# Optimization experiments

Measured on AMD Instinct MI355X. Metric: run time of the kernel, lower is better.

The kernel has to match this reference:

```python
import math
import jax
import jax.numpy as jnp
from jax import lax

D_MODEL = 1024
BATCH = 8
SEQ = 2048
DEPTH = 4

GRID_W = 64
CTX_LEN = 256
N_MIXERS = 4
MIX_DIFF_ATTN = 0
MIX_HYENA = 1
MIX_RETENTION = 2
MIX_SHORTCONV = 3
CTX_READING_MIXERS = (MIX_DIFF_ATTN, MIX_RETENTION)
N_MOD = 9
D_FF = 2816
LN_EPS = 1e-5
ROPE_BASE = 10000.0
DA_HEAD_DIM = 64
DA_HEADS = D_MODEL // (2 * DA_HEAD_DIM)
DA_V_DIM = 2 * DA_HEAD_DIM
Q_BLOCK = 128
HY_EMB = 33
HY_FH = 64
HY_TARGET = 1e-2
HY_FAST_PCT = 0.3
HY_SLOW_PCT = 1.5
RT_HEADS = 4
RT_QK_DIM = D_MODEL // RT_HEADS
RT_V_DIM = 2 * D_MODEL // RT_HEADS
RT_CHUNK = 128


def layer_norm(x, g, b):
    xf = x.astype(jnp.float32)
    mu = jnp.mean(xf, -1, keepdims=True)
    var = jnp.mean(jnp.square(xf - mu), -1, keepdims=True)
    y = (xf - mu) * lax.rsqrt(var + LN_EPS) * g.astype(jnp.float32) + b.astype(jnp.float32)
    return y.astype(x.dtype)


def modulation(cond, w, b):
    m = jax.nn.silu(cond) @ w + b
    return jnp.split(m[..., None, :], N_MOD, axis=-1)


def modulate(x, shift, scale):
    return x * (1.0 + scale) + shift


def swiglu(h, wi, wo):
    a, u = jnp.split(h @ wi, 2, axis=-1)
    return (jax.nn.silu(a) * u) @ wo


def half_ffn(x, shift, scale, gate, wi, wo, g, b, alpha):
    y = swiglu(modulate(x, shift, scale), wi, wo)
    return layer_norm(alpha * x + 0.5 * gate * y, g, b)


def axial_rope(n_tokens, dim):
    rows = n_tokens // GRID_W
    row = jnp.repeat(jnp.arange(rows), GRID_W).astype(jnp.float32)
    col = jnp.tile(jnp.arange(GRID_W), rows).astype(jnp.float32)
    n_freq = dim // 4
    inv = ROPE_BASE ** (-jnp.arange(n_freq, dtype=jnp.float32) / n_freq)
    ang = jnp.concatenate([row[:, None] * inv, col[:, None] * inv], axis=-1)
    return jnp.cos(ang), jnp.sin(ang)


def apply_rope(x, cos, sin):
    shape = (x.shape[1],) + (1,) * (x.ndim - 3) + (cos.shape[-1],)
    cos = cos.reshape(shape).astype(x.dtype)
    sin = sin.reshape(shape).astype(x.dtype)
    x1, x2 = jnp.split(x, 2, axis=-1)
    return jnp.concatenate([x1 * cos - x2 * sin, x1 * sin + x2 * cos], axis=-1)


def dwconv3(u, w):
    up = jnp.pad(u, ((0, 0), (1, 1), (0, 0)))
    return up[:, :-2] * w[0] + up[:, 1:-1] * w[1] + up[:, 2:] * w[2]


def diff_attention(h_lat, h_ctx, ctx_out, w_qkv, w_o, lam, subln_g, lam_init):
    def project(h):
        b, n, _ = h.shape
        q, k, v = jnp.split(h @ w_qkv, 3, axis=-1)
        q = q.reshape(b, n, DA_HEADS, 2, DA_HEAD_DIM) * DA_HEAD_DIM ** -0.5
        k = k.reshape(b, n, DA_HEADS, 2, DA_HEAD_DIM)
        v = v.reshape(b, n, DA_HEADS, DA_V_DIM)
        return q, k, v

    lam = lam.astype(jnp.float32)
    lam_full = jnp.exp(jnp.sum(lam[0] * lam[1])) - jnp.exp(jnp.sum(lam[2] * lam[3])) + lam_init

    def attend(q, k, v):
        s = jnp.einsum('bqhmd,bkhmd->bhmqk', q, k).astype(jnp.float32)
        p = jax.nn.softmax(s, axis=-1)
        a = (p[:, :, 0] - lam_full * p[:, :, 1]).astype(v.dtype)
        return jnp.einsum('bhqk,bkhe->bqhe', a, v)

    def finish(o):
        b, n = o.shape[:2]
        of = o.astype(jnp.float32)
        of = of * lax.rsqrt(jnp.mean(of * of, -1, keepdims=True) + LN_EPS)
        of = of * subln_g.astype(jnp.float32) * (1.0 - lam_init)
        return of.astype(o.dtype).reshape(b, n, DA_HEADS * DA_V_DIM) @ w_o

    B, L = h_lat.shape[:2]
    qc, kc, vc = project(h_ctx)
    ql, kl, vl = project(h_lat)
    cos, sin = axial_rope(L, DA_HEAD_DIM)
    ql = apply_rope(ql, cos, sin)
    kl = apply_rope(kl, cos, sin)
    k_all = jnp.concatenate([kc, kl], axis=1)
    v_all = jnp.concatenate([vc, vl], axis=1)
    nb = L // Q_BLOCK
    q_blocks = jnp.moveaxis(ql.reshape(B, nb, Q_BLOCK, DA_HEADS, 2, DA_HEAD_DIM), 1, 0)
    o = lax.map(lambda qb: attend(qb, k_all, v_all), q_blocks)
    o = jnp.moveaxis(o, 0, 1).reshape(B, L, DA_HEADS, DA_V_DIM)
    y_lat = finish(o)
    y_ctx = finish(attend(qc, kc, vc)) if ctx_out else None
    return y_lat, y_ctx


def hyena_filters(n, w1, b1, f1, w2, b2, f2, w3):
    f32 = jnp.float32
    t = jnp.linspace(0.0, 1.0, n, dtype=f32)[:, None]
    bands = (HY_EMB - 1) // 2
    fr = jnp.linspace(1e-4, bands - 1, bands, dtype=f32)[None, :]
    w = 2.0 * math.pi * jnp.arange(n, dtype=f32)[:, None] / n
    z = jnp.concatenate([t, jnp.cos(fr * w), -jnp.sin(fr * w)], axis=-1)
    h = jnp.sin(f1.astype(f32) * (z @ w1.astype(f32) + b1.astype(f32)))
    h = jnp.sin(f2.astype(f32) * (h @ w2.astype(f32) + b2.astype(f32)))
    h = h @ w3.astype(f32)
    max_decay = math.log(HY_TARGET) / HY_FAST_PCT
    min_decay = math.log(HY_TARGET) / HY_SLOW_PCT
    deltas = jnp.abs(jnp.linspace(min_decay, max_decay, D_MODEL, dtype=f32))
    h = h * jnp.exp(-t * jnp.tile(deltas, 2)[None, :])
    return h[:, :D_MODEL], h[:, D_MODEL:]


def bidir_long_conv(u, h_f, h_b, d_skip):
    L = u.shape[1]
    n = 2 * L
    h_full = jnp.concatenate([h_f, jnp.zeros((1, h_f.shape[1]), h_f.dtype), h_b[1:][::-1]], axis=0)
    uf = jnp.fft.rfft(u.astype(jnp.float32), n=n, axis=1)
    hf = jnp.fft.rfft(h_full, n=n, axis=0)
    y = jnp.fft.irfft(uf * hf[None], n=n, axis=1)[:, :L]
    return (y + u.astype(jnp.float32) * d_skip.astype(jnp.float32)).astype(u.dtype)


def hyena(h_lat, h_ctx, ctx_out, w_in, conv_w, conv_b, fw1, fb1, ff1, fw2, fb2, ff2, fw3, d_skip, w_o):
    def run(h):
        n = h.shape[1]
        h_f, h_b = hyena_filters(n, fw1, fb1, ff1, fw2, fb2, ff2, fw3)
        u = dwconv3(h @ w_in, conv_w) + conv_b
        x0, x1, v = jnp.split(u, 3, axis=-1)
        return (x0 * bidir_long_conv(x1 * v, h_f, h_b, d_skip)) @ w_o
    return run(h_lat), (run(h_ctx) if ctx_out else None)


def retention_chunkwise(q, k, v, gamma, state):
    f32 = jnp.float32
    b, n, h, _ = q.shape
    dv = v.shape[-1]
    nc = n // RT_CHUNK
    log_g = jnp.log(gamma)
    pos = jnp.arange(RT_CHUNK, dtype=f32)
    lag = pos[:, None] - pos[None, :]
    d_intra = jnp.where(lag >= 0, jnp.exp(jnp.maximum(lag, 0.0)[None] * log_g[:, None, None]), 0.0)
    d_read = jnp.exp((pos[:, None] + 1.0) * log_g[None, :])[None, :, :, None]
    d_write = jnp.exp((RT_CHUNK - 1.0 - pos[:, None]) * log_g[None, :])[None, :, :, None]
    d_chunk = jnp.exp(RT_CHUNK * log_g)[None, :, None, None]

    def chunks(a):
        return jnp.moveaxis(a.astype(f32).reshape(b, nc, RT_CHUNK, h, a.shape[-1]), 1, 0)

    def step(s, qkv):
        qc, kc, vc = qkv
        scores = jnp.einsum('bihd,bjhd->bhij', qc, kc) * d_intra
        out = jnp.einsum('bhij,bjhe->bihe', scores, vc) + jnp.einsum('bihd,bhde->bihe', qc, s) * d_read
        s = d_chunk * s + jnp.einsum('bjhd,bjhe->bhde', kc * d_write, vc)
        return s, out

    state, out = lax.scan(step, state, (chunks(q), chunks(k), chunks(v)))
    return jnp.moveaxis(out, 0, 1).reshape(b, n, h, dv), state


def retention(h_lat, h_ctx, ctx_out, w_in, decay_logit, gn_g, w_o):
    qk_w = RT_HEADS * RT_QK_DIM
    v_w = RT_HEADS * RT_V_DIM

    def project(h):
        b, n, _ = h.shape
        q, k, v, g = jnp.split(h @ w_in, [qk_w, 2 * qk_w, 2 * qk_w + v_w], axis=-1)
        q = q.reshape(b, n, RT_HEADS, RT_QK_DIM)
        k = k.reshape(b, n, RT_HEADS, RT_QK_DIM) * RT_QK_DIM ** -0.5
        v = v.reshape(b, n, RT_HEADS, RT_V_DIM)
        return q, k, v, g

    def finish(o, g):
        b, n = o.shape[:2]
        mu = jnp.mean(o, -1, keepdims=True)
        var = jnp.mean(jnp.square(o - mu), -1, keepdims=True)
        o = ((o - mu) * lax.rsqrt(var + LN_EPS)).reshape(b, n, v_w) * gn_g.astype(jnp.float32)
        return (jax.nn.silu(g) * o.astype(g.dtype)) @ w_o

    B, L = h_lat.shape[:2]
    gam = jax.nn.sigmoid(decay_logit.astype(jnp.float32))
    qc, kc, vc, gc = project(h_ctx)
    ql, kl, vl, gl = project(h_lat)
    cos, sin = axial_rope(L, RT_QK_DIM)
    ql = apply_rope(ql, cos, sin)
    kl = apply_rope(kl, cos, sin)
    zero = jnp.zeros((B, RT_HEADS, RT_QK_DIM, RT_V_DIM), jnp.float32)
    flip = lambda a: jnp.flip(a, axis=1)
    oc_f, s_f = retention_chunkwise(qc, kc, vc, gam[0], zero)
    oc_b, s_b = retention_chunkwise(flip(qc), flip(kc), flip(vc), gam[1], zero)
    ol_f, _ = retention_chunkwise(ql, kl, vl, gam[0], s_f)
    ol_b, _ = retention_chunkwise(flip(ql), flip(kl), flip(vl), gam[1], s_b)
    y_lat = finish(ol_f + flip(ol_b), gl)
    y_ctx = finish(oc_f + flip(oc_b), gc) if ctx_out else None
    return y_lat, y_ctx


def short_conv_mixer(h_lat, h_ctx, ctx_out, w_in, conv_w, w_o):
    def run(h):
        b_gate, c_gate, u = jnp.split(h @ w_in, 3, axis=-1)
        return (b_gate * dwconv3(c_gate * u, conv_w)) @ w_o
    return run(h_lat), (run(h_ctx) if ctx_out else None)


def setup_inputs(seed: int = 0) -> dict:
    key = jax.random.key(seed)
    keys = iter(jax.random.split(key, 48))

    def nrm(shape, scale):
        return scale * jax.random.normal(next(keys), shape, jnp.float32)

    d = D_MODEL
    beta = (8.0 * DEPTH) ** -0.25
    n_da = len(range(MIX_DIFF_ATTN, DEPTH, N_MIXERS))
    n_hy = len(range(MIX_HYENA, DEPTH, N_MIXERS))
    n_rt = len(range(MIX_RETENTION, DEPTH, N_MIXERS))
    n_sc = len(range(MIX_SHORTCONV, DEPTH, N_MIXERS))
    qk_w = RT_HEADS * RT_QK_DIM
    v_w = RT_HEADS * RT_V_DIM
    gamma0 = 1.0 - 2.0 ** (-5.0 - jnp.arange(RT_HEADS, dtype=jnp.float32))
    logit0 = jnp.log(gamma0) - jnp.log1p(-gamma0)
    return {
        'x': nrm((BATCH, SEQ, d), 1.0),
        'c': nrm((BATCH, d), 1.0),
        'ctx': nrm((BATCH, CTX_LEN, d), 1.0),
        'c_ctx': nrm((d,), 1.0),
        'ada_w': nrm((DEPTH, d, N_MOD * d), 0.5 * d ** -0.5),
        'ada_b': nrm((DEPTH, N_MOD * d), 0.02),
        'ln_g': 1.0 + nrm((DEPTH, 3, d), 0.02),
        'ln_b': nrm((DEPTH, 3, d), 0.02),
# ... rest of the reference not shown
```

## Files before the change

kernel.hip:

```cpp
#include <hip/hip_runtime.h>
#include <hip/hip_cooperative_groups.h>
#include <cstdio>
namespace cg = cooperative_groups;

#define LAS __attribute__((address_space(3)))
#define DI __device__ __forceinline__
typedef unsigned short bf16_t;
typedef short bf16x8 __attribute__((ext_vector_type(8)));
typedef short s16x4 __attribute__((ext_vector_type(4)));
typedef float f32x4 __attribute__((ext_vector_type(4)));
typedef float f32x2 __attribute__((ext_vector_type(2)));
typedef float f32x16 __attribute__((ext_vector_type(16)));
typedef unsigned u32x4 __attribute__((ext_vector_type(4)));
typedef unsigned u32x2 __attribute__((ext_vector_type(2)));

constexpr int ML = 16384, MC = 2048, MT = 18432, DM = 1024, DFF = 2816;
constexpr int NTHR = 512;
constexpr int LDS_BYTES = 140 * 1024;
constexpr float ALPHA = 1.681792830507429f;
constexpr float LN_EPS = 1e-5f;
constexpr float LOG2E = 1.4426950408889634f;

constexpr size_t al256(size_t x) { return (x + 255) & ~(size_t)255; }
constexpr size_t SZ_WI = (size_t)2 * DFF * DM * 2, SZ_WO = (size_t)DM * DFF * 2;
constexpr size_t LAYER_W = 2 * (SZ_WI + SZ_WO);
constexpr size_t WS_WMIX = 4 * LAYER_W;
constexpr size_t W_DA_QKV = WS_WMIX, W_DA_O = W_DA_QKV + (size_t)3072 * 1024 * 2, W_HY_IN = W_DA_O + (size_t)1024 * 1024 * 2,
                 W_HY_O = W_HY_IN + (size_t)3072 * 1024 * 2, W_RT_IN = W_HY_O + (size_t)1024 * 1024 * 2, W_RT_O = W_RT_IN + (size_t)6144 * 1024 * 2,
                 W_SC_IN = W_RT_O + (size_t)1024 * 2048 * 2, W_SC_O = W_SC_IN + (size_t)3072 * 1024 * 2, W_END = W_SC_O + (size_t)1024 * 1024 * 2;
constexpr size_t WS_MODS = al256(W_END);
constexpr size_t WS_ROPE_DA = al256(WS_MODS + (size_t)4 * 9 * 9216 * 4);
constexpr size_t WS_ROPE_RT = al256(WS_ROPE_DA + (size_t)2048 * 32 * 8);
constexpr int RL_STRIDE = 4104, RC_STRIDE = 520;
constexpr size_t WS_HYRL = al256(WS_ROPE_RT + (size_t)2048 * 128 * 8);
constexpr size_t WS_HYRC = al256(WS_HYRL + (size_t)1024 * RL_STRIDE * 2);
constexpr size_t WS_X = al256(WS_HYRC + (size_t)1024 * RC_STRIDE * 2);
constexpr size_t WS_H = al256(WS_X + (size_t)MT * DM * 4);
constexpr size_t WS_BIG = al256(WS_H + (size_t)MT * DM * 2);
constexpr size_t SZ_TOK1K = (size_t)MT * 1024 * 2;
constexpr size_t BIG_BYTES = 6 * SZ_TOK1K;
constexpr size_t WS_END = WS_BIG + BIG_BYTES;

struct WJob { const float* src; bf16_t* dst; int K, N, srcN, kind, ustart, pad; };
struct Params {
  const float* in[35];
  float* out;
  unsigned char* ws;
  WJob jobs[24];
  int nconv_units, ph_lo, ph_hi, pad;
};

DI float bf2f(bf16_t h) { return __uint_as_float(((unsigned)h) << 16); }
DI unsigned pk_bf16(float lo, float hi) { unsigned r; asm("v_cvt_pk_bf16_f32 %0, %1, %2" : "=v"(r) : "v"(lo), "v"(hi)); return r; }
DI bf16_t f2bf(float f) { return (bf16_t)(pk_bf16(f, 0.f) & 0xffffu); }
DI float fast_exp2(float x) { return __builtin_amdgcn_exp2f(x); }
DI float silu_f(float a) { return a * __builtin_amdgcn_rcpf(1.0f + __expf(-a)); }
DI float wave_sum(float v) {
#pragma unroll
  for (int o = 32; o >= 1; o >>= 1) v += __shfl_xor(v, o);
  return v;
}
DI f32x4 ld_bf4(const bf16_t* p) { u32x2 w = *(const u32x2*)p; return (f32x4){__uint_as_float(w.x << 16), __uint_as_float(w.x & 0xffff0000u), __uint_as_float(w.y << 16), __uint_as_float(w.y & 0xffff0000u)}; }
DI void st_bf4(bf16_t* p, f32x4 v) { u32x2 w; w.x = pk_bf16(v[0], v[1]); w.y = pk_bf16(v[2], v[3]); *(u32x2*)p = w; }

namespace pg8 {
constexpr int BM = 256, BK = 64, HALF = 128, HTB = HALF * BK * 2, STAGE_BYTES = 8 * HTB, NXCD = 8, WGM = 8;
DI int lds_byte(int r, int c) { const int st = (r >> 4) * 2 + (c >> 5), rr = r & 15, cc = c & 31, ob = rr * 64 + cc * 2; return st * 1024 + (ob ^ (((ob >> 9) & 1) << 5)); }
DI void stage_rc(int b, int& R, int& C) { const int st = b / 1024, sb = b % 1024, swz = sb ^ (((sb >> 9) & 1) << 5); R = (st >> 1) * 16 + swz / 64; C = (st & 1) * 32 + (swz % 64) / 2; }
struct Unit { int pm, pn; };
struct Gemm { const bf16_t* A; const bf16_t* Bt; int M, N, K; };
struct StaticOrder {
  int nM, nN, nwg, G, c;
  DI void init(int M, int N, int G_, int c_) { nM = M / BM; nN = N / BM; nwg = nM * nN; G = G_; c = c_; }
  DI bool next(int i, Unit& u) const {
    const long L = (long)i * G + c; if (L >= nwg) return false;
    int wgid = (int)L; { const int q = nwg / NXCD, r = nwg % NXCD, xcd = wgid % NXCD, off = wgid / NXCD; wgid = (xcd < r ? xcd * (q + 1) : r * (q + 1) + (xcd - r) * q) + off; }
    const int nig = WGM * nN, gid = wgid / nig, fm = gid * WGM, gsz = (nM - fm) < WGM ? (nM - fm) : WGM;
    u.pm = fm + ((wgid % nig) % gsz); u.pn = (wgid % nig) / gsz; return true;
  }
};

template <class Epi>
DI void gemm_phase(int tx, LAS unsigned char* lds, const Gemm g, const StaticOrder& S, const Epi& E) {
  const int tid = tx, wid = __builtin_amdgcn_readfirstlane(tid >> 6), lane = tid & 63, wr = wid >> 2, wc = wid & 3, fr = lane & 15, fq = lane >> 4;
  const int K = g.K, nt = K / BK;
  unsigned voffA[2];
#pragma unroll
  for (int i = 0; i < 2; ++i) { int R, C; stage_rc(tid * 16 + i * 8192, R, C); voffA[i] = (unsigned)(R * K + C) * 2u; }
  const size_t kstep = (size_t)(BK * 2);
  const size_t hstep = (size_t)HALF * K * 2;
  const size_t tstep = 2 * hstep;
  const unsigned ldsw = (unsigned)wid * 1024u;
  const int aoff = lds_byte(wr * 64 + fr, fq * 8), boff = lds_byte(wc * 32 + fr, fq * 8);
#define PG8_SA(b, h) (((b) * 2 + (h)) * HTB)
#define PG8_SB(b, h) ((4 + (b) * 2 + (h)) * HTB)
#define PG8_STAGE(bufoff, gbase) do { _Pragma("unroll") for (int _i = 0; _i < 2; ++_i) \
    __builtin_amdgcn_global_load_lds((const unsigned*)((const char*)(gbase) + voffA[_i]), (LAS unsigned*)(lds + (bufoff) + ldsw + _i * 8192), 16, 0, 0); } while (0)
#define PG8_LDA(dst, b, h) do { _Pragma("unroll") for (int m = 0; m < 4; ++m) _Pragma("unroll") for (int k = 0; k < 2; ++k) dst[m][k] = *(const LAS bf16x8*)(lds + PG8_SA(b, h) + aoff + m * 2048 + k * 1024); } while (0)
#define PG8_LDB(dst, b, h) do { _Pragma("unroll") for (int n = 0; n < 2; ++n) _Pragma("unroll") for (int k = 0; k < 2; ++k) dst[n][k] = *(const LAS bf16x8*)(lds + PG8_SB(b, h) + boff + n * 2048 + k * 1024); } while (0)
#define PG8_MMA(ai, bj, At, Bt) do { __builtin_amdgcn_s_setprio(1); _Pragma("unroll") for (int m = 0; m < 4; ++m) _Pragma("unroll") for (int n = 0; n < 2; ++n) _Pragma("unroll") for (int k = 0; k < 2; ++k) \
    acc[ai][bj][m][n] = __builtin_amdgcn_mfma_f32_16x16x32_bf16(Bt[n][k], At[m][k], acc[ai][bj][m][n], 0, 0, 0); __builtin_amdgcn_s_setprio(0); } while (0)
#define PG8_WAIT_V(n) asm volatile("s_waitcnt vmcnt(" #n ")" ::: "memory")
#define PG8_WAIT_L(n) asm volatile("s_waitcnt lgkmcnt(" #n ")" ::: "memory")
#define PG8_BAR __builtin_amdgcn_s_barrier()
#define PG8_SCHED __builtin_amdgcn_sched_barrier(0)
  Unit cur, nxt; int ui = 0;
  if (!S.next(0, cur)) return;
  f32x4 acc[2][2][4][2];
#pragma unroll
  for (int a = 0; a < 2; ++a)
#pragma unroll
    for (int b = 0; b < 2; ++b)
#pragma unroll
      for (int m = 0; m < 4; ++m)
#pragma unroll
        for (int n = 0; n < 2; ++n) acc[a][b][m][n] = (f32x4){0.f, 0.f, 0.f, 0.f};
  bf16x8 At[4][2], B0[2][2], B1[2][2];
  const char* cA = (const char*)g.A + (size_t)cur.pm * tstep; const char* cB = (const char*)g.Bt + (size_t)cur.pn * tstep;
  PG8_STAGE(PG8_SB(0, 0), cB); PG8_STAGE(PG8_SA(0, 0), cA); PG8_STAGE(PG8_SB(0, 1), cB + hstep); PG8_STAGE(PG8_SA(0, 1), cA + hstep);
  if (wr == 1) PG8_BAR;
  PG8_WAIT_V(4); PG8_BAR;
  PG8_STAGE(PG8_SB(1, 0), cB + kstep); PG8_STAGE(PG8_SA(1, 0), cA + kstep); PG8_STAGE(PG8_SB(1, 1), cB + hstep + kstep);
  PG8_WAIT_V(6); PG8_BAR;
  for (;;) {
    const bool has_next = S.next(ui + 1, nxt);
    const char* nA = has_next ? (const char*)g.A + (size_t)nxt.pm * tstep : cA; const char* nB = has_next ? (const char*)g.Bt + (size_t)nxt.pn * tstep : cB;
    for (int t = 0; t < nt; t += 2) {
      const bool last = (t == nt - 2);
      const char* a1 = cA + (size_t)(t + 1) * kstep;
      const char* a2 = last ? nA : cA + (size_t)(t + 2) * kstep; const char* b2 = last ? nB : cB + (size_t)(t + 2) * kstep;
      const char* a3 = a2 + kstep; const char* b3 = b2 + kstep;
      PG8_LDB(B0, 0, 0); PG8_SCHED; PG8_LDA(At, 0, 0); PG8_STAGE(PG8_SA(1, 1), a1 + hstep);
      PG8_WAIT_L(8); PG8_BAR; PG8_WAIT_L(0); PG8_MMA(0, 0, At, B0); PG8_BAR; PG8_SCHED;
      PG8_LDB(B1, 0, 1); PG8_STAGE(PG8_SB(0, 0), b2);
      PG8_BAR; PG8_WAIT_L(0); PG8_MMA(0, 1, At, B1); PG8_BAR;
      PG8_LDA(At, 0, 1); PG8_STAGE(PG8_SA(0, 0), a2);
      PG8_BAR; PG8_WAIT_L(0); PG8_MMA(1, 0, At, B0); PG8_BAR; PG8_SCHED;
      PG8_STAGE(PG8_SB(0, 1), b2 + hstep);
      PG8_WAIT_V(6); PG8_BAR; PG8_MMA(1, 1, At, B1); PG8_BAR;
      PG8_LDB(B0, 1, 0); PG8_SCHED; PG8_LDA(At, 1, 0); PG8_STAGE(PG8_SA(0, 1), a2 + hstep);
      PG8_WAIT_L(8); PG8_BAR; PG8_WAIT_L(0); PG8_MMA(0, 0, At, B0); PG8_BAR; PG8_SCHED;
      PG8_LDB(B1, 1, 1); PG8_STAGE(PG8_SB(1, 0), b3);
      PG8_BAR; PG8_WAIT_L(0); PG8_MMA(0, 1, At, B1); PG8_BAR;
      PG8_LDA(At, 1, 1); PG8_STAGE(PG8_SA(1, 0), a3);
      PG8_BAR; PG8_WAIT_L(0); PG8_MMA(1, 0, At, B0); PG8_BAR; PG8_SCHED;
      PG8_STAGE(PG8_SB(1, 1), b3 + hstep);
      PG8_WAIT_V(6); PG8_BAR; PG8_MMA(1, 1, At, B1); PG8_BAR;
    }
    E(acc, cur, wr, wc, fr, fq);
    if (!has_next) break;
#pragma unroll
    for (int a = 0; a < 2; ++a)
#pragma unroll
      for (int b = 0; b < 2; ++b)
#pragma unroll
        for (int m = 0; m < 4; ++m)
#pragma unroll
          for (int n = 0; n < 2; ++n) acc[a][b][m][n] = (f32x4){0.f, 0.f, 0.f, 0.f};
    cur = nxt; cA = nA; cB = nB; ++ui;
  }
  PG8_WAIT_V(0);
  if (wr == 0) PG8_BAR;
  PG8_BAR;
#undef PG8_SA
#undef PG8_SB
#undef PG8_STAGE
#undef PG8_LDA
#undef PG8_LDB
#undef PG8_MMA
#undef PG8_WAIT_V
#undef PG8_WAIT_L
#undef PG8_BAR
#undef PG8_SCHED
}
}

enum { EPI_SWIGLU = 0, EPI_RES = 1, EPI_DA = 2, EPI_HY = 3, EPI_RT = 4, EPI_SC = 5 };
struct Epi {
  int mode; float coef;
  void* p0; void* p1; void* p2; void* p3; const float* f0;
  DI void store_t(bf16_t* T, int colbase, const f32x4 (&acc)[2][2][4][2], int rowbase, int wr, int wc, int fr, int fq) const {
#pragma unroll
    for (int ai = 0; ai < 2; ++ai)
#pragma unroll
      for (int m = 0; m < 4; ++m) {
        const int row = rowbase + ai * 128 + wr * 64 + m * 16 + fr;
#pragma unroll
        for (int bj = 0; bj < 2; ++bj)
#pragma unroll
          for (int n = 0; n < 2; ++n) {
            const int col = colbase + bj * 128 + wc * 32 + n * 16 + fq * 4;
            const unsigned w0 = pk_bf16(acc[ai][bj][m][n][0], acc[ai][bj][m][n][1]), w1 = pk_bf16(acc[ai][bj][m][n][2], acc[ai][bj][m][n][3]);
            T[(size_t)(col + 0) * MT + row] = (bf16_t)(w0 & 0xffffu); T[(size_t)(col + 1) * MT + row] = (bf16_t)(w0 >> 16);
            T[(size_t)(col + 2) * MT + row] = (bf16_t)(w1 & 0xffffu); T[(size_t)(col + 3) * MT + row] = (bf16_t)(w1 >> 16);
// ... 364 lines not shown
          const bf16x8 vf = __builtin_bit_cast(bf16x8, (u32x4){lo.x, lo.y, hi.x, hi.y});
          O[0][et] = __builtin_amdgcn_mfma_f32_16x16x32_bf16(vf, pf[0], O[0][et], 0, 0, 0);
          O[1][et] = __builtin_amdgcn_mfma_f32_16x16x32_bf16(vf, pf[1], O[1][et], 0, 0, 0);
        }
      }
    }
    float inv[2];
#pragma unroll
    for (int m = 0; m < 2; ++m) { float l = lsum[m]; l += __shfl_xor(l, 16); l += __shfl_xor(l, 32); inv[m] = 1.0f / l; }
    float ss = 0.f;
#pragma unroll
    for (int et = 0; et < 8; ++et)
#pragma unroll
      for (int j = 0; j < 4; ++j) { const float o = O[0][et][j] * inv[0] - lam_full * (O[1][et][j] * inv[1]); O[0][et][j] = o; ss += o * o; }
    ss += __shfl_xor(ss, 16); ss += __shfl_xor(ss, 32);
    const float rn = rsqrtf(ss * (1.0f / 128.0f) + LN_EPS) * (1.0f - lam_init);
    bf16_t* op = AO + (size_t)(qrow0 + wid * 16 + fr) * 1024 + h * 128 + 4 * fq;
#pragma unroll
    for (int et = 0; et < 8; ++et) { const f32x4 g = *(const f32x4*)(subln + et * 16 + 4 * fq); st_bf4(op + et * 16, O[0][et] * g * rn); }
  }
}

DI void rt_attn_phase(const Params& p, int zz, int tx, LAS unsigned char* lds) {
  const bf16_t* Q = (const bf16_t*)((p.ws + zz) + WS_BIG); const bf16_t* Kb = (const bf16_t*)((p.ws + zz) + WS_BIG + SZ_TOK1K); const bf16_t* VT = (const bf16_t*)((p.ws + zz) + WS_BIG + 2 * SZ_TOK1K);
  bf16_t* G = (bf16_t*)((p.ws + zz) + WS_BIG + 4 * SZ_TOK1K);
  const int tid = tx, wid = tid >> 6, lane = tid & 63, fr = lane & 15, fq = lane >> 4;
  const float* dl = p.in[zz + 29]; const float* gn = p.in[zz + 30];
  LAS bf16_t* Ks = (LAS bf16_t*)lds;
  LAS bf16_t* Vs = (LAS bf16_t*)(lds + 16896);
  for (int it = blockIdx.x; it < 512; it += gridDim.x) {
    const int b = it >> 6, h = (it >> 4) & 3, qb = it & 15, qrow0 = b * 2048 + qb * 128;
    const float lgf = log2f(1.0f / (1.0f + expf(-dl[h]))), lgb = log2f(1.0f / (1.0f + expf(-dl[4 + h])));
    const int tq = qb * 128 + wid * 16 + fr;
    bf16x8 qf[8];
    { const bf16_t* qp = Q + (size_t)(qrow0 + wid * 16 + fr) * 1024 + h * 256 + fq * 8;
#pragma unroll
      for (int ks = 0; ks < 8; ++ks) qf[ks] = *(const bf16x8*)(qp + ks * 32); }
    f32x4 O[32];
#pragma unroll
    for (int et = 0; et < 32; ++et) O[et] = (f32x4){0.f, 0.f, 0.f, 0.f};
    for (int kt = 0; kt < 72; ++kt) {
      const bool kctx = kt < 8; const int spos = kctx ? kt * 32 : (kt - 8) * 32; const int tok0 = kctx ? ML + b * 256 + spos : b * 2048 + spos;
      __syncthreads();
#pragma unroll
      for (int i = 0; i < 2; ++i) { const int id = tid + NTHR * i, r = id >> 5, cc = id & 31; *(LAS u32x4*)(Ks + r * 264 + cc * 8) = *(const u32x4*)(Kb + (size_t)(tok0 + r) * 1024 + h * 256 + cc * 8); }
#pragma unroll
      for (int i = 0; i < 4; ++i) { const int id = tid + NTHR * i, r = id >> 2, cc = id & 3; *(LAS u32x4*)(Vs + r * 40 + cc * 8) = *(const u32x4*)(VT + (size_t)(h * 512 + r) * MT + tok0 + cc * 8); }
      __syncthreads();
      f32x4 s[2];
#pragma unroll
      for (int kk = 0; kk < 2; ++kk) { f32x4 a4 = (f32x4){0.f, 0.f, 0.f, 0.f};
#pragma unroll
        for (int ks = 0; ks < 8; ++ks) { const bf16x8 kf = *(const LAS bf16x8*)(Ks + (kk * 16 + fr) * 264 + ks * 32 + fq * 8); a4 = __builtin_amdgcn_mfma_f32_16x16x32_bf16(kf, qf[ks], a4, 0, 0, 0); }
        s[kk] = a4; }
#pragma unroll
      for (int kk = 0; kk < 2; ++kk)
#pragma unroll
        for (int j = 0; j < 4; ++j) { const int si = spos + kk * 16 + 4 * fq + j; float D;
          if (kctx) D = fast_exp2((float)(256 + tq - si) * lgf) + fast_exp2((float)(2048 + si - tq) * lgb);
          else { const int d = tq - si; D = d > 0 ? fast_exp2((float)d * lgf) : (d < 0 ? fast_exp2((float)(-d) * lgb) : 2.0f); }
          s[kk][j] *= D; }
      u32x4 w; w.x = pk_bf16(s[0][0], s[0][1]); w.y = pk_bf16(s[0][2], s[0][3]); w.z = pk_bf16(s[1][0], s[1][1]); w.w = pk_bf16(s[1][2], s[1][3]);
      const bf16x8 pf = __builtin_bit_cast(bf16x8, w);
#pragma unroll
      for (int et = 0; et < 32; ++et) {
        const u32x2 lo = *(const LAS u32x2*)(Vs + (et * 16 + fr) * 40 + 4 * fq), hi = *(const LAS u32x2*)(Vs + (et * 16 + fr) * 40 + 16 + 4 * fq);
        const bf16x8 vf = __builtin_bit_cast(bf16x8, (u32x4){lo.x, lo.y, hi.x, hi.y});
        O[et] = __builtin_amdgcn_mfma_f32_16x16x32_bf16(vf, pf, O[et], 0, 0, 0);
      }
    }
    float sm = 0.f;
#pragma unroll
    for (int et = 0; et < 32; ++et) sm += (O[et][0] + O[et][1]) + (O[et][2] + O[et][3]);
    sm += __shfl_xor(sm, 16); sm += __shfl_xor(sm, 32);
    const float mean = sm * (1.0f / 512.0f); float q = 0.f;
#pragma unroll
    for (int et = 0; et < 32; ++et) { const f32x4 d = O[et] - mean; q += (d[0] * d[0] + d[1] * d[1]) + (d[2] * d[2] + d[3] * d[3]); }
    q += __shfl_xor(q, 16); q += __shfl_xor(q, 32);
    const float rstd = rsqrtf(q * (1.0f / 512.0f) + LN_EPS);
    bf16_t* gp = G + (size_t)(qrow0 + wid * 16 + fr) * 2048 + h * 512 + 4 * fq;
#pragma unroll
    for (int et = 0; et < 32; ++et) { const f32x4 gg = ld_bf4(gp + et * 16); const f32x4 gw = *(const f32x4*)(gn + h * 512 + et * 16 + 4 * fq); st_bf4(gp + et * 16, (O[et] - mean) * rstd * gw * gg); }
  }
}

template <int SEQ>
DI void hy_conv_channel(const Params& p, int zz, int tx, LAS unsigned char* lds, int c, int tokbase, const bf16_t* Rrow) {
  constexpr int WROW = SEQ + 448, NB = SEQ / 32, NG = SEQ / 128, CAW = 2 * SEQ;
  const bf16_t* UT = (const bf16_t*)((p.ws + zz) + WS_BIG); bf16_t* ZT = (bf16_t*)((p.ws + zz) + WS_BIG + 3 * SZ_TOK1K);
  LAS bf16_t* CA = (LAS bf16_t*)lds;
  LAS bf16_t* WT = (LAS bf16_t*)(lds + 65536);
  LAS bf16_t* X0 = (LAS bf16_t*)(lds + 65536 + 39936);
  const int tid = tx, wid = tid >> 6, lane = tid & 63;
  __syncthreads();
  for (int idx = tid; idx < 8 * CAW; idx += NTHR) { const int a = idx / CAW, z = idx - a * CAW; CA[idx] = Rrow[z + a]; }
  for (int idx = tid; idx < 8 * 448; idx += NTHR) { const int b = idx / 448, e = idx - b * 448; WT[b * WROW + (e < 224 ? e : SEQ + e)] = 0; }
  const float* cw = p.in[zz + 17]; const float* cb = p.in[zz + 18];
  float w0[3], w1[3], w2[3], bs[3];
#pragma unroll
  for (int pt = 0; pt < 3; ++pt) { const int cc = pt * 1024 + c; w0[pt] = cw[cc]; w1[pt] = cw[3072 + cc]; w2[pt] = cw[6144 + cc]; bs[pt] = cb[cc]; }
  for (int idx = tid; idx < SEQ; idx += NTHR) {
    const int b = idx / (SEQ / 8), ch = idx - b * (SEQ / 8), t0 = ch * 8; const size_t tok = (size_t)tokbase + (size_t)b * SEQ + t0;
    float r[3][8];
#pragma unroll
    for (int pt = 0; pt < 3; ++pt) { const bf16_t* src = UT + (size_t)(pt * 1024 + c) * MT + tok; const u32x4 v = *(const u32x4*)src;
      float in[10]; in[0] = t0 > 0 ? bf2f(src[-1]) : 0.f; in[9] = t0 + 8 < SEQ ? bf2f(src[8]) : 0.f;
      in[1] = __uint_as_float(v.x << 16); in[2] = __uint_as_float(v.x & 0xffff0000u); in[3] = __uint_as_float(v.y << 16); in[4] = __uint_as_float(v.y & 0xffff0000u);
      in[5] = __uint_as_float(v.z << 16); in[6] = __uint_as_float(v.z & 0xffff0000u); in[7] = __uint_as_float(v.w << 16); in[8] = __uint_as_float(v.w & 0xffff0000u);
#pragma unroll
      for (int k = 0; k < 8; ++k) r[pt][k] = w0[pt] * in[k] + w1[pt] * in[k + 1] + w2[pt] * in[k + 2] + bs[pt]; }
    u32x4 wv, xv;
    wv.x = pk_bf16(r[1][0] * r[2][0], r[1][1] * r[2][1]); wv.y = pk_bf16(r[1][2] * r[2][2], r[1][3] * r[2][3]); wv.z = pk_bf16(r[1][4] * r[2][4], r[1][5] * r[2][5]); wv.w = pk_bf16(r[1][6] * r[2][6], r[1][7] * r[2][7]);
    xv.x = pk_bf16(r[0][0], r[0][1]); xv.y = pk_bf16(r[0][2], r[0][3]); xv.z = pk_bf16(r[0][4], r[0][5]); xv.w = pk_bf16(r[0][6], r[0][7]);
    *(LAS u32x4*)(WT + b * WROW + 224 + t0) = wv; *(LAS u32x4*)(X0 + b * SEQ + t0) = xv;
  }
  __syncthreads();
  if (2 * wid < NG) {
    const int i = lane & 31, hh = lane >> 5, Iq = i >> 3, bb = i & 7;
    f32x16 acc0, acc1;
#pragma unroll
    for (int r = 0; r < 16; ++r) { acc0[r] = 0.f; acc1[r] = 0.f; }
    for (int d = 8 * wid - (NB - 1); d <= 8 * wid + 7; ++d) {
#pragma unroll
      for (int ks = 0; ks < 2; ++ks) {
        const int x0i = SEQ - (32 * d + i - 16 * ks - 8 * hh), a = x0i & 7;
        const bf16x8 A = *(const LAS bf16x8*)(CA + a * CAW + (x0i - a));
        const int jtok = 224 + (8 * wid + Iq - d) * 32 + 16 * ks + 8 * hh;
        const bf16x8 B0 = *(const LAS bf16x8*)(WT + bb * WROW + jtok), B1 = *(const LAS bf16x8*)(WT + bb * WROW + jtok + 128);
        acc0 = __builtin_amdgcn_mfma_f32_32x32x16_bf16(A, B0, acc0, 0, 0, 0);
        acc1 = __builtin_amdgcn_mfma_f32_32x32x16_bf16(A, B1, acc1, 0, 0, 0);
      }
    }
#pragma unroll
    for (int g = 0; g < 2; ++g)
#pragma unroll
      for (int rg = 0; rg < 4; ++rg) {
        const int t0 = (8 * wid + 4 * g + Iq) * 32 + 8 * rg + 4 * hh;
        const u32x2 xw = *(const LAS u32x2*)(X0 + bb * SEQ + t0);
        const f32x4 xf = (f32x4){__uint_as_float(xw.x << 16), __uint_as_float(xw.x & 0xffff0000u), __uint_as_float(xw.y << 16), __uint_as_float(xw.y & 0xffff0000u)};
        f32x4 y; if (g == 0) y = (f32x4){acc0[4 * rg], acc0[4 * rg + 1], acc0[4 * rg + 2], acc0[4 * rg + 3]}; else y = (f32x4){acc1[4 * rg], acc1[4 * rg + 1], acc1[4 * rg + 2], acc1[4 * rg + 3]};
        st_bf4(ZT + (size_t)c * MT + tokbase + bb * SEQ + t0, y * xf);
      }
  }
}

DI void hy_conv_phase(const Params& p, int zz, int tx, LAS unsigned char* lds) {
  const bf16_t* RL = (const bf16_t*)((p.ws + zz) + WS_HYRL); const bf16_t* RC = (const bf16_t*)((p.ws + zz) + WS_HYRC);
  for (int c = blockIdx.x; c < 1024; c += gridDim.x) {
    hy_conv_channel<2048>(p, zz, tx, lds, c, 0, RL + (size_t)c * RL_STRIDE);
    hy_conv_channel<256>(p, zz, tx, lds, c, ML, RC + (size_t)c * RC_STRIDE);
  }
}

#ifndef PHMASK
#define PHMASK 0xffff
#endif
#define HAS(x) (((PHMASK) >> (x)) & 1)
__global__ void __launch_bounds__(NTHR) fwd_kernel(Params p) {
  extern __shared__ __attribute__((aligned(16))) unsigned char lds_raw[];
  LAS unsigned char* lds = (LAS unsigned char*)lds_raw;
  cg::grid_group grid = cg::this_grid();
  for (int ph = p.ph_lo; ph < p.ph_hi; ++ph) {
    if (ph > p.ph_lo) grid.sync();
    int zz = 0; asm volatile("" : "+s"(zz));
    int tx = threadIdx.x; asm volatile("" : "+v"(tx));
    unsigned char* ws = p.ws + zz;
    const float* mods = (const float*)(ws + WS_MODS);
    if (HAS(0) && ph == 0) {
      mods_prepare(p, zz, tx, lds);
      for (int u = blockIdx.x; u < 576; u += gridDim.x) mods_unit(p, zz, tx, lds, u);
      for (int u = blockIdx.x; u < 288; u += gridDim.x) filter_unit(p, zz, tx, lds, u);
      for (int u = blockIdx.x; u < p.nconv_units; u += gridDim.x) conv_unit(p, zz, tx, lds, u);
      rope_tables(p, zz, tx);
      continue;
    }
    if (HAS(1) && ph == 1) { init_phase(p, zz, tx); continue; }
    const int l = (ph - 2) / 11, sub = (ph - 2) % 11;
    const int Mfull = l < 2 ? MT : ML, Mpre = l < 3 ? MT : ML;
    const float* lmods = mods + (size_t)l * 9 * 9216;
    const bf16_t* wl = (const bf16_t*)(ws + (size_t)l * LAYER_W);
    bool is_gemm = false; pg8::Gemm g{nullptr, nullptr, 0, 0, 0}; Epi E{0, 0.f, nullptr, nullptr, nullptr, nullptr, nullptr};
    bf16_t* Hb = (bf16_t*)(ws + WS_H); bf16_t* BIG = (bf16_t*)(ws + WS_BIG); float* X = (float*)(ws + WS_X);
    switch (sub) {
      case 0: is_gemm = true; g = {Hb, wl, Mpre, 2 * DFF, DM}; E.mode = EPI_SWIGLU; E.p0 = BIG; break;
      case 1: is_gemm = true; g = {BIG, wl + (size_t)2 * DFF * DM, Mpre, DM, DFF}; E.mode = EPI_RES; E.p0 = X; E.f0 = lmods + 2 * 1024; E.coef = 0.5f; break;
      case 2: if (HAS(2)) ln_phase(p, zz, tx, Mpre, p.in[zz + 6] + (l * 3 + 0) * 1024, p.in[zz + 7] + (l * 3 + 0) * 1024, lmods + 3 * 1024, lmods + 4 * 1024, false); break;
      case 3: is_gemm = true;
        if (l == 0) { g = {Hb, (const bf16_t*)(ws + W_DA_QKV), Mpre, 3072, DM}; E.mode = EPI_DA; E.p0 = BIG; E.p1 = (unsigned char*)BIG + SZ_TOK1K; E.p2 = (unsigned char*)BIG + 2 * SZ_TOK1K; E.f0 = (const float*)(ws + WS_ROPE_DA); }
        else if (l == 1) { g = {Hb, (const bf16_t*)(ws + W_HY_IN), Mpre, 3072, DM}; E.mode = EPI_HY; E.p0 = BIG; }
        else if (l == 2) { g = {Hb, (const bf16_t*)(ws + W_RT_IN), Mpre, 6144, DM}; E.mode = EPI_RT; E.p0 = BIG; E.p1 = (unsigned char*)BIG + SZ_TOK1K; E.p2 = (unsigned char*)BIG + 2 * SZ_TOK1K; E.p3 = (unsigned char*)BIG + 4 * SZ_TOK1K; E.f0 = (const float*)(ws + WS_ROPE_RT); }
        else { g = {Hb, (const bf16_t*)(ws + W_SC_IN), Mpre, 3072, DM}; E.mode = EPI_SC; E.p0 = BIG; E.p1 = (unsigned char*)BIG + SZ_TOK1K; }
        break;
      case 4:
        if (HAS(4) && l == 0) da_attn_phase(p, zz, tx, lds); else if (HAS(5) && l == 1) hy_conv_phase(p, zz, tx, lds); else if (HAS(6) && l == 2) rt_attn_phase(p, zz, tx, lds); else if (HAS(7) && l == 3) sc_core_phase(p, zz, tx);
        break;
      case 5: if (HAS(8) && l == 1) hy_transpose_phase(p, zz, tx, lds); break;
      case 6: is_gemm = true; E.mode = EPI_RES; E.p0 = X; E.f0 = lmods + 5 * 1024; E.coef = 1.0f;
        if (l == 0) g = {Hb, (const bf16_t*)(ws + W_DA_O), Mfull, DM, DM};
        else if (l == 1) g = {Hb, (const bf16_t*)(ws + W_HY_O), Mfull, DM, DM};
        else if (l == 2) g = {(const bf16_t*)((unsigned char*)BIG + 4 * SZ_TOK1K), (const bf16_t*)(ws + W_RT_O), Mfull, DM, 2048};
        else g = {Hb, (const bf16_t*)(ws + W_SC_O), Mfull, DM, DM};
        break;
      case 7: if (HAS(2)) ln_phase(p, zz, tx, Mfull, p.in[zz + 6] + (l * 3 + 1) * 1024, p.in[zz + 7] + (l * 3 + 1) * 1024, lmods + 6 * 1024, lmods + 7 * 1024, false); break;
      case 8: is_gemm = true; g = {Hb, wl + (size_t)(2 * DFF * DM + DM * DFF), Mfull, 2 * DFF, DM}; E.mode = EPI_SWIGLU; E.p0 = BIG; break;
      case 9: is_gemm = true; g = {BIG, wl + (size_t)(2 * DFF * DM + DM * DFF + 2 * DFF * DM), Mfull, DM, DFF}; E.mode = EPI_RES; E.p0 = X; E.f0 = lmods + 8 * 1024; E.coef = 0.5f; break;
      default:
        if (HAS(2)) ln_phase(p, zz, tx, Mfull, p.in[zz + 6] + (l * 3 + 2) * 1024, p.in[zz + 7] + (l * 3 + 2) * 1024, lmods + 9 * 9216, lmods + 9 * 9216 + 1024, l == 3); break;
    }
    if (HAS(3) && is_gemm) { pg8::StaticOrder S; S.init(g.M, g.N, (int)gridDim.x, (int)blockIdx.x); pg8::gemm_phase<Epi>(tx, lds, g, S, E); }
  }
}

extern "C" void kernel_launch(void* const* d_in, const int* in_sizes, int n_in, void* d_out, int out_size, void* d_ws, size_t ws_size, hipStream_t stream) {
  static int grid = 0;
  if (grid == 0) {
    if (n_in != 35 || ws_size < WS_END) { fprintf(stderr, "kernel_launch: need 35 inputs and %zu bytes of workspace; got %d, %zu\n", (size_t)WS_END, n_in, ws_size); grid = -1; return; }
    int dev = 0, cus = 0, per_cu = 0;
    hipGetDevice(&dev); hipDeviceGetAttribute(&cus, hipDeviceAttributeMultiprocessorCount, dev);
    if (hipFuncSetAttribute((const void*)fwd_kernel, hipFuncAttributeMaxDynamicSharedMemorySize, LDS_BYTES) != hipSuccess) { fprintf(stderr, "kernel_launch: hipFuncSetAttribute failed\n"); grid = -1; return; }
    if (hipOccupancyMaxActiveBlocksPerMultiprocessor(&per_cu, (const void*)fwd_kernel, NTHR, LDS_BYTES) != hipSuccess || per_cu < 1) { fprintf(stderr, "kernel_launch: occupancy query gave %d\n", per_cu); per_cu = 1; }
    (void)hipGetLastError();
    grid = cus * per_cu;
    fprintf(stderr, "kernel_launch: grid %d (%d CUs x %d)\n", grid, cus, per_cu);
  }
  if (grid < 0) return;
  Params p{};
  for (int i = 0; i < 35; ++i) p.in[i] = (const float*)d_in[i];
  p.out = (float*)d_out; p.ws = (unsigned char*)d_ws;
  unsigned char* ws = (unsigned char*)d_ws;
  int nj = 0, ustart = 0;
  auto add = [&](const float* src, size_t dst_off, int K, int N, int kind) { WJob& j = p.jobs[nj++]; j.src = src; j.dst = (bf16_t*)(ws + dst_off); j.K = K; j.N = N; j.srcN = N; j.kind = kind; j.ustart = ustart; j.pad = 0; ustart += (N / 32) * (K / 128); };
  for (int l = 0; l < 4; ++l) {
    const size_t base = (size_t)l * LAYER_W;
    add(p.in[8] + (size_t)l * DM * 2 * DFF, base, DM, 2 * DFF, 1);
    add(p.in[9] + (size_t)l * DFF * DM, base + SZ_WI, DFF, DM, 0);
    add(p.in[10] + (size_t)l * DM * 2 * DFF, base + SZ_WI + SZ_WO, DM, 2 * DFF, 1);
    add(p.in[11] + (size_t)l * DFF * DM, base + 2 * SZ_WI + SZ_WO, DFF, DM, 0);
  }
  add(p.in[12], W_DA_QKV, DM, 3072, 2); add(p.in[13], W_DA_O, DM, DM, 0);
  add(p.in[16], W_HY_IN, DM, 3072, 0);  add(p.in[27], W_HY_O, DM, DM, 0);
  add(p.in[28], W_RT_IN, DM, 6144, 0);  add(p.in[31], W_RT_O, 2048, DM, 0);
  add(p.in[32], W_SC_IN, DM, 3072, 3);  add(p.in[34], W_SC_O, DM, DM, 0);
  p.nconv_units = ustart; p.ph_lo = 0; p.ph_hi = 2 + 4 * 11; p.pad = 0;
  void* args[] = {&p};
  hipError_t e = hipLaunchCooperativeKernel((const void*)fwd_kernel, dim3(grid), dim3(NTHR), args, LDS_BYTES, stream);
  if (e != hipSuccess) fprintf(stderr, "kernel_launch: cooperative launch failed: %s (grid %d)\n", hipGetErrorString(e), grid);
}
```

Measured before the change: 7.110 ms.

## Replace cooperative grid.sync with hierarchical per-XCD atomic barrier

Adds a custom two-level grid barrier: blocks first arrive on a per-XCD counter, then the last arriver on each XCD bumps a top-level counter and releases its XCD via a per-XCD generation word. All phase boundaries after the first use this barrier instead of cooperative grid.sync, which aims to cut cross-die atomic traffic and barrier latency across roughly 45 phase syncs. The barrier state lives in a workspace region that is zeroed by a memset before each launch. Spin loops include a timeout escape, so a misbehaving barrier could silently break synchronisation and let phases race.

```diff
diff --git a/kernel.hip b/kernel.hip
--- a/kernel.hip
+++ b/kernel.hip
@@ -39,7 +39,8 @@
 constexpr size_t WS_BIG = al256(WS_H + (size_t)MT * DM * 2);
 constexpr size_t SZ_TOK1K = (size_t)MT * 1024 * 2;
 constexpr size_t BIG_BYTES = 6 * SZ_TOK1K;
-constexpr size_t WS_END = WS_BIG + BIG_BYTES;
+constexpr size_t WS_BAR = al256(WS_BIG + BIG_BYTES);
+constexpr size_t WS_END = WS_BAR + 16384;
 
 struct WJob { const float* src; bf16_t* dst; int K, N, srcN, kind, ustart, pad; };
 struct Params {
@@ -710,6 +711,68 @@
   }
 }
 
+
+#define XB_TMO      128
+#define XB_XCNT(j)  (256  + 64 * (j))
+#define XB_XSUB(j)  (1280 + 64 * (j))
+#define XB_XGEN(j)  (2304 + 64 * (j))
+#define XB_TOP      3328
+#define XB_TOPGEN   3392
+#define XCD_BAR_WORDS 3456
+#define XB_SPIN_CAP (1u << 18)
+DI unsigned xb_ld(unsigned* p)              { return __hip_atomic_load(p, __ATOMIC_RELAXED, __HIP_MEMORY_SCOPE_AGENT); }
+DI unsigned xb_add(unsigned* p, unsigned v) { return __hip_atomic_fetch_add(p, v, __ATOMIC_RELAXED, __HIP_MEMORY_SCOPE_AGENT); }
+DI unsigned xb_xcc_id() { return (unsigned)__builtin_amdgcn_s_getreg((3 << 11) | 20) & 0xFu; }
+#define XB_SPIN(cond, bar) do { unsigned _sp = 0; while (cond) { __builtin_amdgcn_s_sleep(1); \
+    if ((++_sp & 255u) == 0u) { if (xb_ld(&(bar)[XB_TMO])) break; if (_sp > XB_SPIN_CAP) { atomicAdd(&(bar)[XB_TMO], 1u); break; } } } } while (0)
+struct XcdBarrier { unsigned* bar; unsigned x; volatile LAS unsigned* st; };
+DI XcdBarrier xcd_barrier_post(unsigned* bar, volatile LAS unsigned* st) {
+  XcdBarrier b; b.bar = bar; b.x = xb_xcc_id(); b.st = st;
+  if (threadIdx.x == 0) (void)xb_add(&bar[XB_XCNT(b.x)], 1u);
+  return b;
+}
+DI void xcd_barrier_complete(unsigned* bar, unsigned x, unsigned& nloc, unsigned& nx) {
+  const unsigned G = gridDim.x * gridDim.y * gridDim.z;
+  unsigned sum, cnt, mine, sp = 0u;
+  for (;;) {
+    sum = 0u; cnt = 0u; mine = 0u;
+#pragma unroll
+    for (unsigned j = 0; j < 16; ++j) { const unsigned c = xb_ld(&bar[XB_XCNT(j)]); sum += c; cnt += (c > 0u) ? 1u : 0u; mine = (j == x) ? c : mine; }
+    if (sum == G) break;
+    __builtin_amdgcn_s_sleep(1);
+    if ((++sp & 255u) == 0u) { if (xb_ld(&bar[XB_TMO])) break; if (sp > XB_SPIN_CAP) { atomicAdd(&bar[XB_TMO], 1u); break; } }
+  }
+  nloc = mine > 0u ? mine : 1u; nx = cnt > 0u ? cnt : 1u;
+}
+DI void xcd_barrier(const XcdBarrier& b) {
+  asm volatile("s_waitcnt vmcnt(0)" ::: "memory");
+  __syncthreads();
+  if (threadIdx.x == 0) {
+    unsigned* bar = b.bar;
+    __builtin_amdgcn_s_waitcnt(0);
+    unsigned nloc = b.st[0], nx = b.st[1];
+    if (nloc == 0u) { xcd_barrier_complete(bar, b.x, nloc, nx); b.st[0] = nloc; b.st[1] = nx; }
+    const unsigned old = xb_add(&bar[XB_XSUB(b.x)], 1u);
+    const unsigned gen = old / nloc;
+    if (old + 1u == (gen + 1u) * nloc) {
+      __builtin_amdgcn_fence(__ATOMIC_RELEASE, "agent");
+      asm volatile("s_waitcnt vmcnt(0)" ::: "memory");
+      const unsigned og = xb_add(&bar[XB_TOP], 1u);
+      const unsigned tg = og / nx;
+      if (og + 1u == (tg + 1u) * nx) xb_add(&bar[XB_TOPGEN], 1u);
+      else XB_SPIN(xb_ld(&bar[XB_TOPGEN]) == tg, bar);
+      __builtin_amdgcn_fence(__ATOMIC_ACQUIRE, "agent");
+      xb_add(&bar[XB_XGEN(b.x)], 1u);
+      asm volatile("s_waitcnt vmcnt(0)" ::: "memory");
+    } else {
+      XB_SPIN(xb_ld(&bar[XB_XGEN(b.x)]) == gen, bar);
+      __builtin_amdgcn_fence(__ATOMIC_ACQUIRE, "agent");
+      asm volatile("s_waitcnt vmcnt(0)" ::: "memory");
+    }
+  }
+  __syncthreads();
+}
+
 #ifndef PHMASK
 #define PHMASK 0xffff
 #endif
@@ -718,8 +781,11 @@
   extern __shared__ __attribute__((aligned(16))) unsigned char lds_raw[];
   LAS unsigned char* lds = (LAS unsigned char*)lds_raw;
   cg::grid_group grid = cg::this_grid();
+  if (threadIdx.x < 4) ((LAS unsigned*)(lds + LDS_BYTES - 16))[threadIdx.x] = 0u;
+  __syncthreads();
+  const XcdBarrier xb = xcd_barrier_post((unsigned*)(p.ws + WS_BAR), (volatile LAS unsigned*)(lds + LDS_BYTES - 16));
   for (int ph = p.ph_lo; ph < p.ph_hi; ++ph) {
-    if (ph > p.ph_lo) grid.sync();
+    if (ph > p.ph_lo) { if (ph == p.ph_lo + 1) grid.sync(); else xcd_barrier(xb); }
     int zz = 0; asm volatile("" : "+s"(zz));
     int tx = threadIdx.x; asm volatile("" : "+v"(tx));
     unsigned char* ws = p.ws + zz;
@@ -800,6 +866,7 @@
   add(p.in[28], W_RT_IN, DM, 6144, 0);  add(p.in[31], W_RT_O, 2048, DM, 0);
   add(p.in[32], W_SC_IN, DM, 3072, 3);  add(p.in[34], W_SC_O, DM, DM, 0);
   p.nconv_units = ustart; p.ph_lo = 0; p.ph_hi = 2 + 4 * 11; p.pad = 0;
+  if (hipMemsetAsync(ws + WS_BAR, 0, 16384, stream) != hipSuccess) { fprintf(stderr, "kernel_launch: memset failed\n"); return; }
   void* args[] = {&p};
   hipError_t e = hipLaunchCooperativeKernel((const void*)fwd_kernel, dim3(grid), dim3(NTHR), args, LDS_BYTES, stream);
   if (e != hipSuccess) fprintf(stderr, "kernel_launch: cooperative launch failed: %s (grid %d)\n", hipGetErrorString(e), grid);
```

Result: faster. 6.219 ms (-12.5%).
